# Performance work log

Measured on AMD Instinct MI355X. Metric: run time of the kernel, lower is better.

Reference implementation:

```python
import math
import jax, jax.numpy as jnp
from jax import lax
import numpy as np

D_MODEL = 1024
BATCH = 1
SEQ = 16384
DEPTH = 1

EPS = 1e-6
SSM_WIDTH = 512
SSM_GROUP = 16
SSM_GROUPS = SSM_WIDTH // SSM_GROUP
SSM_STATE = 64
DT_MIN = 1e-3
DT_MAX = 1e-1
NSA_HEADS = 8
NSA_KV_HEADS = 2
GQA_RATIO = NSA_HEADS // NSA_KV_HEADS
HEAD_DIM = 64
NSA_WIDTH = NSA_HEADS * HEAD_DIM
KV_WIDTH = NSA_KV_HEADS * HEAD_DIM
CMP_LEN = 32
CMP_STRIDE = 16
CMP_HIDDEN = 256
SLC_LEN = 64
N_SEL = 16
N_LOCAL = 2
WINDOW = 512
Q_BLOCK = 128
BIG = 1e4
REL_BUCKETS = 32
REL_MAX_DIST = 128
D_FF = -(-8 * D_MODEL // (3 * 256)) * 256

IN_SIZES = [SSM_WIDTH, NSA_WIDTH] + [KV_WIDTH] * 6 + [3 * NSA_HEADS, 2 * D_MODEL]
IN_COLS = sum(IN_SIZES)
IN_SPLITS = [int(v) for v in np.cumsum(IN_SIZES)[:-1]]


def rmsnorm(x, g):
    x32 = x.astype(jnp.float32)
    y = x32 * lax.rsqrt(jnp.mean(x32 * x32, axis=-1, keepdims=True) + EPS)
    return (y * g.astype(jnp.float32)).astype(x.dtype)


def masked_softmax(logits, mask):
    l = jnp.where(mask, logits.astype(jnp.float32), -1e30)
    m = jnp.max(l, axis=-1, keepdims=True)
    p = jnp.exp(l - m) * mask
    return p / jnp.maximum(jnp.sum(p, axis=-1, keepdims=True), 1e-30)


def t5_bucket(dist):
    n = jnp.maximum(dist, 0)
    max_exact = REL_BUCKETS // 2
    nf = jnp.maximum(n, 1).astype(jnp.float32)
    large = max_exact + (jnp.log(nf / max_exact) / math.log(REL_MAX_DIST / max_exact)
                         * (REL_BUCKETS - max_exact)).astype(jnp.int32)
    large = jnp.minimum(large, REL_BUCKETS - 1)
    return jnp.where(n < max_exact, n, large)


def head_bias(rel_bias, dist):
    b = rel_bias.astype(jnp.float32)[t5_bucket(dist)]
    b = b.reshape(dist.shape + (NSA_KV_HEADS, GQA_RATIO))
    return jnp.transpose(b, (2, 3, 0, 1))


def s5_mixer(u, a_re, a_im, log_dt, b_re, b_im, c_re, c_im, d, w_glu):
    bsz, s, _ = u.shape
    f32 = jnp.float32
    lam = lax.complex(a_re.astype(f32), a_im.astype(f32))
    dt = jnp.exp(log_dt.astype(f32))[:, None]
    lam_bar = jnp.exp(lam * dt)
    b = lax.complex(b_re.astype(f32), b_im.astype(f32))
    b_bar = ((lam_bar - 1.0) / lam)[..., None] * b
    c = lax.complex(c_re.astype(f32), c_im.astype(f32))
    ug = u.astype(f32).reshape(bsz, s, SSM_GROUPS, SSM_GROUP)
    bu = jnp.einsum("bsgc,gpc->bsgp", ug.astype(jnp.complex64), b_bar)
    a = jnp.broadcast_to(lam_bar, bu.shape)

    def combine(e1, e2):
        a1, x1 = e1
        a2, x2 = e2
        return a1 * a2, a2 * x1 + x2

    _, states = lax.associative_scan(combine, (a, bu), axis=1)
    y = jnp.einsum("bsgp,gcp->bsgc", states, c).real \
        + d.astype(f32).reshape(SSM_GROUPS, SSM_GROUP) * ug
    y = y.reshape(bsz, s, SSM_WIDTH).astype(u.dtype)
    z = jax.nn.gelu(y)
    return z * jax.nn.sigmoid(z @ w_glu)


def compress(k, pos, w1, w2):
    bsz, s = k.shape[0], k.shape[1]
    n_cmp = (s - CMP_LEN) // CMP_STRIDE + 1
    idx = np.arange(n_cmp)[:, None] * CMP_STRIDE + np.arange(CMP_LEN)[None, :]
    blocks = k[:, idx] + pos[None, None, :, None, :]
    blocks = jnp.transpose(blocks, (0, 1, 3, 2, 4)).reshape(bsz, n_cmp, NSA_KV_HEADS, CMP_LEN * HEAD_DIM)
    return jax.nn.gelu(blocks @ w1) @ w2


def nsa_mixer(q, kc, vc, ks, vs, kw, vw, gates, rel_bias):
    bsz, s = q.shape[0], q.shape[1]
    n_cmp = kc.shape[1]
    n_slc = s // SLC_LEN
    n_sel = min(N_SEL, n_slc)
    n_qblk = s // Q_BLOCK
    cmp_end = jnp.asarray(np.arange(n_cmp) * CMP_STRIDE + CMP_LEN - 1, dtype=jnp.int32)
    ratio = SLC_LEN // CMP_STRIDE
    front = CMP_LEN // CMP_STRIDE - 1
    w_ov = [float(v) for v in np.convolve(np.ones(ratio), np.ones(CMP_LEN // CMP_STRIDE))]
    back = ratio * n_slc + len(w_ov) - 1 - front - n_cmp
    ks_t = jnp.transpose(ks.reshape(bsz, n_slc, SLC_LEN, NSA_KV_HEADS, HEAD_DIM), (0, 3, 1, 2, 4))
    vs_t = jnp.transpose(vs.reshape(bsz, n_slc, SLC_LEN, NSA_KV_HEADS, HEAD_DIM), (0, 3, 1, 2, 4))
    pad_w = ((0, 0), (WINDOW, 0), (0, 0), (0, 0))
    kw_pad = jnp.pad(kw, pad_w)
    vw_pad = jnp.pad(vw, pad_w)
    tab_t = rel_bias.astype(jnp.float32).T.reshape(NSA_KV_HEADS, GQA_RATIO, REL_BUCKETS)
    bi = jnp.arange(bsz).reshape(bsz, 1, 1, 1)
    gi = jnp.arange(NSA_KV_HEADS).reshape(1, NSA_KV_HEADS, 1, 1)
    gi6 = jnp.arange(NSA_KV_HEADS).reshape(1, NSA_KV_HEADS, 1, 1, 1, 1)
    ri6 = jnp.arange(GQA_RATIO).reshape(1, 1, GQA_RATIO, 1, 1, 1)
    blk = jnp.arange(n_slc)

    def block(i):
        s0 = i * Q_BLOCK
        t = s0 + jnp.arange(Q_BLOCK)
        qb = lax.dynamic_slice_in_dim(q, s0, Q_BLOCK, axis=1)
        gb = lax.dynamic_slice_in_dim(gates, s0, Q_BLOCK, axis=1)
        dist_c = t[:, None] - cmp_end[None, :]
        logit_c = jnp.einsum("bqgrd,bngd->bgrqn", qb, kc) + head_bias(rel_bias, dist_c)
        p_c = masked_softmax(logit_c, dist_c >= 0)
        o_c = jnp.einsum("bgrqn,bngd->bqgrd", p_c.astype(vc.dtype), vc)
        imp = jnp.pad(p_c.sum(axis=2), ((0, 0), (0, 0), (0, 0), (front, back)))
        p_slc = sum(w_ov[o] * imp[..., o:o + ratio * n_slc:ratio] for o in range(len(w_ov)))
        cur = t // SLC_LEN
        valid = blk[None, :] <= cur[:, None]
        forced = valid & ((blk[None, :] == 0) | (blk[None, :] >= cur[:, None] - (N_LOCAL - 1)))
        score = jnp.where(forced, BIG, jnp.where(valid, p_slc, -BIG))
        _, sel = lax.top_k(score, n_sel)
        ks_g = ks_t[bi, gi, sel]
        vs_g = vs_t[bi, gi, sel]
        pos_s = sel[..., None] * SLC_LEN + jnp.arange(SLC_LEN)
        dist_s = t[None, None, :, None, None] - pos_s
        bias_s = tab_t[gi6, ri6, t5_bucket(dist_s)[:, :, None]]
        logit_s = jnp.einsum("bqgrd,bgqksd->bgrqks", qb, ks_g) + bias_s
        kflat = n_sel * SLC_LEN
        p_s = masked_softmax(logit_s.reshape(bsz, NSA_KV_HEADS, GQA_RATIO, Q_BLOCK, kflat),
                             (dist_s >= 0).reshape(bsz, NSA_KV_HEADS, 1, Q_BLOCK, kflat))
        o_s = jnp.einsum("bgrqk,bgqkd->bqgrd", p_s.astype(vs.dtype),
                         vs_g.reshape(bsz, NSA_KV_HEADS, Q_BLOCK, kflat, HEAD_DIM))
        kwb = lax.dynamic_slice_in_dim(kw_pad, s0, WINDOW + Q_BLOCK, axis=1)
        vwb = lax.dynamic_slice_in_dim(vw_pad, s0, WINDOW + Q_BLOCK, axis=1)
        pos_w = s0 - WINDOW + jnp.arange(WINDOW + Q_BLOCK)
        dist_w = t[:, None] - pos_w[None, :]
        mask_w = (dist_w >= 0) & (dist_w < WINDOW) & (pos_w[None, :] >= 0)
        logit_w = jnp.einsum("bqgrd,bkgd->bgrqk", qb, kwb) + head_bias(rel_bias, dist_w)
        p_w = masked_softmax(logit_w, mask_w)
        o_w = jnp.einsum("bgrqk,bkgd->bqgrd", p_w.astype(vw.dtype), vwb)
        o = gb[..., 0:1] * o_c + gb[..., 1:2] * o_s + gb[..., 2:3] * o_w
        return o.reshape(bsz, Q_BLOCK, NSA_WIDTH)

    out = lax.map(block, jnp.arange(n_qblk))
    return jnp.transpose(out, (1, 0, 2, 3)).reshape(bsz, s, NSA_WIDTH)


def setup_inputs(seed: int = 0) -> dict:
    key = jax.random.key(seed)
    ks = jax.random.split(key, 32)
    nrm = lambda k, shape, scale: jax.random.normal(k, shape, jnp.float32) * scale
    L = DEPTH
    n_idx = jnp.arange(SSM_STATE, dtype=jnp.float32)
    return {
        "x": nrm(ks[0], (BATCH, SEQ, D_MODEL), 1.0),
        "norm_mix_g": 1.0 + nrm(ks[1], (L, D_MODEL), 0.01),
        "w_in": nrm(ks[2], (L, D_MODEL, IN_COLS), D_MODEL ** -0.5),
        "ssm_a_re": -0.5 + nrm(ks[3], (L, SSM_GROUPS, SSM_STATE), 0.01),
        "ssm_a_im": math.pi * n_idx + nrm(ks[4], (L, SSM_GROUPS, SSM_STATE), 0.01),
        "ssm_log_dt": jax.random.uniform(ks[5], (L, SSM_GROUPS), jnp.float32,
                                         math.log(DT_MIN), math.log(DT_MAX)),
        "ssm_b_re": nrm(ks[6], (L, SSM_GROUPS, SSM_STATE, SSM_GROUP), (2 * SSM_GROUP) ** -0.5),
        "ssm_b_im": nrm(ks[7], (L, SSM_GROUPS, SSM_STATE, SSM_GROUP), (2 * SSM_GROUP) ** -0.5),
        "ssm_c_re": nrm(ks[8], (L, SSM_GROUPS, SSM_GROUP, SSM_STATE), SSM_STATE ** -0.5),
        "ssm_c_im": nrm(ks[9], (L, SSM_GROUPS, SSM_GROUP, SSM_STATE), SSM_STATE ** -0.5),
        "ssm_d": nrm(ks[10], (L, SSM_WIDTH), 1.0),
        "ssm_w_glu": nrm(ks[11], (L, SSM_WIDTH, SSM_WIDTH), SSM_WIDTH ** -0.5),
        "w_up_ssm": nrm(ks[12], (L, SSM_WIDTH, D_MODEL), SSM_WIDTH ** -0.5),
        "cmp_pos_k": nrm(ks[13], (L, CMP_LEN, HEAD_DIM), 0.1),
        "cmp_pos_v": nrm(ks[14], (L, CMP_LEN, HEAD_DIM), 0.1),
        "cmp_w1_k": nrm(ks[15], (L, CMP_LEN * HEAD_DIM, CMP_HIDDEN), (CMP_LEN * HEAD_DIM) ** -0.5),
        "cmp_w2_k": nrm(ks[16], (L, CMP_HIDDEN, HEAD_DIM), CMP_HIDDEN ** -0.5),
        "cmp_w1_v": nrm(ks[17], (L, CMP_LEN * HEAD_DIM, CMP_HIDDEN), (CMP_LEN * HEAD_DIM) ** -0.5),
        "cmp_w2_v": nrm(ks[18], (L, CMP_HIDDEN, HEAD_DIM), CMP_HIDDEN ** -0.5),
        "rel_bias": nrm(ks[19], (REL_BUCKETS, NSA_HEADS), 0.5),
        "w_up_nsa": nrm(ks[20], (L, NSA_WIDTH, D_MODEL), NSA_WIDTH ** -0.5),
        "w_out": nrm(ks[21], (L, D_MODEL, D_MODEL), D_MODEL ** -0.5),
        "norm_ffn_g": 1.0 + nrm(ks[22], (L, D_MODEL), 0.01),
        "w_ffn_gate": nrm(ks[23], (L, D_MODEL, D_FF), D_MODEL ** -0.5),
        "w_ffn_up": nrm(ks[24], (L, D_MODEL, D_FF), D_MODEL ** -0.5),
        "w_ffn_down": nrm(ks[25], (L, D_FF, D_MODEL), D_FF ** -0.5),
        "norm_final_g": 1.0 + nrm(ks[26], (D_MODEL,), 0.01),
    }


def reference(x, norm_mix_g, w_in, ssm_a_re, ssm_a_im, ssm_log_dt, ssm_b_re, ssm_b_im,
              ssm_c_re, ssm_c_im, ssm_d, ssm_w_glu, w_up_ssm, cmp_pos_k, cmp_pos_v,
              cmp_w1_k, cmp_w2_k, cmp_w1_v, cmp_w2_v, rel_bias, w_up_nsa, w_out,
              norm_ffn_g, w_ffn_gate, w_ffn_up, w_ffn_down, norm_final_g):
    bsz, s, _ = x.shape
    kv_shape = (bsz, s, NSA_KV_HEADS, HEAD_DIM)
    for l in range(DEPTH):
        h = rmsnorm(x, norm_mix_g[l])
# ... rest of the reference not shown
```

## Files before the change

kernel.hip:

```cpp
#include <hip/hip_runtime.h>
#include <hip/hip_cooperative_groups.h>
#include <cstdio>
#include <cstdint>
namespace cg = cooperative_groups;

#ifndef MK_N_LAUNCHES
#define MK_N_LAUNCHES 1
#endif

namespace pg8 {
#define PG8_LAS __attribute__((address_space(3)))
typedef unsigned short bf16_t;
typedef short bf16x8 __attribute__((ext_vector_type(8)));
typedef float f32x4 __attribute__((ext_vector_type(4)));
typedef unsigned u32x4 __attribute__((ext_vector_type(4)));
constexpr int BM = 256, BK = 64, HALF = 128, HTB = HALF * BK * 2, STAGE_BYTES = 8 * HTB, NXCD = 8, WGM = 8;

__host__ __device__ __forceinline__ int lds_byte(int r, int c) { const int st = (r >> 4) * 2 + (c >> 5), rr = r & 15, cc = c & 31, ob = rr * 64 + cc * 2; return st * 1024 + (ob ^ (((ob >> 9) & 1) << 5)); }
__host__ __device__ __forceinline__ void stage_rc(int b, int& R, int& C) { const int st = b / 1024, sb = b % 1024, swz = sb ^ (((sb >> 9) & 1) << 5); R = (st >> 1) * 16 + swz / 64; C = (st & 1) * 32 + (swz % 64) / 2; }
__host__ __device__ __forceinline__ int perm32(int rho) { const int n = rho >> 4, i = rho & 15; return 8 * (i >> 2) + 4 * n + (i & 3); }

struct Unit { int pm, pn, ks, seg; };
struct Gemm { const bf16_t* A; const bf16_t* Bt; int M, N, K, ld; const bf16_t* A2; const bf16_t* Bt2; };

// ... 731 lines not shown
__device__ __forceinline__ void s_scores(const bf16x8 (&kf)[8], const bf16x8 q0, const bf16x8 q1, bool cst, float cbs, const LAS float* BT, int hd, int tt, int j, int q, float sub, f32x4 (&sa)[4]) {
    if (cst) {
#pragma unroll
        for (int mt = 0; mt < 4; ++mt) { const float ini = cbs - sub; sa[mt] = (f32x4){ini, ini, ini, ini}; } }
    else { const LAS float* xb = BT + hd * 256 + (191 - tt + 64 * j + 4 * q);
#pragma unroll
        for (int mt = 0; mt < 4; ++mt)
#pragma unroll
            for (int r = 0; r < 4; ++r) sa[mt][r] = xb[16 * mt + r] - sub; }
#pragma unroll
    for (int mt = 0; mt < 4; ++mt) { sa[mt] = MFMA16(kf[mt * 2], q0, sa[mt]); sa[mt] = MFMA16(kf[mt * 2 + 1], q1, sa[mt]); }
}
template <bool MASKED> __device__ __forceinline__ void s_softmax(f32x4 (&sa)[4], float& tm, float& ls) {
    tm = sa[0][0];
#pragma unroll
    for (int mt = 0; mt < 4; ++mt)
#pragma unroll
        for (int r = 0; r < 4; ++r) tm = fmaxf(tm, sa[mt][r]);
    tm = xmax32(xmax16(tm)); ls = 0.f;
#pragma unroll
    for (int mt = 0; mt < 4; ++mt)
#pragma unroll
        for (int r = 0; r < 4; ++r) { const float e = __builtin_amdgcn_exp2f(sa[mt][r] - tm); sa[mt][r] = (!MASKED || sa[mt][r] > -1e29f) ? e : 0.f; ls += sa[mt][r]; }
    ls = xsum32(xsum16(ls));
}
__device__ __forceinline__ void load_kf(const AttnPtrs& P, int lane, int j, bf16x8 (&kf)[8]) {
    const bf16* kp = P.KS + (size_t)(64 * j + (lane & 15)) * 64 + 8 * (lane >> 4);
#pragma unroll
    for (int mt = 0; mt < 4; ++mt) { kf[mt * 2] = *(const bf16x8*)(kp + (size_t)mt * 16 * 64); kf[mt * 2 + 1] = *(const bf16x8*)(kp + (size_t)mt * 16 * 64 + 32); }
}
__device__ __forceinline__ void load_vf(const AttnPtrs& P, int lane, int j, bf16x8 (&vf)[8]) {
    const bf16x8* vt = P.VTS + (size_t)j * 8 * 64 + lane;
#pragma unroll
    for (int e = 0; e < 8; ++e) vf[e] = vt[e * 64];
}
__device__ __forceinline__ void s_chunk(const bf16x8 (&kf)[8], const bf16x8 (&vf)[8], int j, int ch, int n, bool cst, float cbs, const LAS float* BT, const LAS unsigned short* list,
                                        const LAS unsigned char* qt, unsigned char* slab, int tile0, int c, int q, int hd, int hs) {
    const int sidx = 4 * ch + (c >> 2); const bool valid = sidx < n; const int sl = (int)list[j * 64 + (valid ? sidx : 0)]; const int tokl = sl / 13, r = tokl * 4 + hd;
    const LAS unsigned char* qr = qt + r * 128; const bf16x8 q0 = *(const LAS bf16x8*)(qr + ((q ^ (r & 7)) << 4)), q1 = *(const LAS bf16x8*)(qr + (((q + 4) ^ (r & 7)) << 4));
    float tm = ((const LAS float*)(qt + 65536))[r], ls; f32x4 sa[4]; bool second = false;
#pragma unroll 1
    for (;;) {
        s_scores(kf, q0, q1, cst, cbs, BT, hd, tile0 + tokl, j, q, tm, sa);
        if (second) { float mx = sa[0][0];
#pragma unroll
            for (int mt = 0; mt < 4; ++mt)
#pragma unroll
                for (int r4 = 0; r4 < 4; ++r4) mx = fmaxf(mx, sa[mt][r4]);
            mx = xmax32(xmax16(mx)); tm += mx;
#pragma unroll
            for (int mt = 0; mt < 4; ++mt)
#pragma unroll
                for (int r4 = 0; r4 < 4; ++r4) sa[mt][r4] -= mx; }
        ls = 0.f;
#pragma unroll
        for (int mt = 0; mt < 4; ++mt)
#pragma unroll
            for (int r4 = 0; r4 < 4; ++r4) { sa[mt][r4] = __builtin_amdgcn_exp2f(sa[mt][r4]); ls += sa[mt][r4]; }
        ls = xsum32(xsum16(ls));
        if (second || !__any(!(ls < 1e30f))) break;
        second = true; }
    const bf16x8 p0 = pack8(sa[0][0], sa[0][1], sa[0][2], sa[0][3], sa[1][0], sa[1][1], sa[1][2], sa[1][3]), p1 = pack8(sa[2][0], sa[2][1], sa[2][2], sa[2][3], sa[3][0], sa[3][1], sa[3][2], sa[3][3]);
    unsigned char* po = slab + ((size_t)(sl * 4 + hd) * 64 + 16 * q) * 2;
    unsigned pw[8];
#pragma unroll
    for (int dt = 0; dt < 4; ++dt) { f32x4 oa = {0.f, 0.f, 0.f, 0.f}; oa = MFMA16(vf[dt * 2], p0, oa); oa = MFMA16(vf[dt * 2 + 1], p1, oa); pw[2 * dt] = cvt_pk_bf16(oa[0], oa[1]); pw[2 * dt + 1] = cvt_pk_bf16(oa[2], oa[3]); }
    if (valid) { *(v4u*)po = (v4u){pw[0], pw[1], pw[2], pw[3]}; *(v4u*)(po + 16) = (v4u){pw[4], pw[5], pw[6], pw[7]}; }
    if (valid && q == 0) *(f32x2*)(slab + PML_OFF + (size_t)(sl * 4 + hd) * 8) = (f32x2){tm, ls};
}
__device__ __forceinline__ void attn_stageB(const AttnPtrs& P, int lane, int wave, int tile0, int g, LAS unsigned char* lds, unsigned char* slab) {
    const int T = tile0 >> 6, c = lane & 15, q = lane >> 4, hd = c & 3, hs = g * 4 + hd;
    if (T <= 15) return;
    LAS unsigned* cnt = (LAS unsigned*)(lds + AT_CNT); const LAS unsigned short* list = (const LAS unsigned short*)(lds + AT_LIST); const LAS float* BT = (const LAS float*)(lds + AT_BT);
    const LAS unsigned char* qt = lds + AT_SC;
    const float cbs = BT[hd * 256 + 64];
#define GRAB_ISSUE(tv) { tv = 0; if (lane == 0) tv = (int)__hip_atomic_fetch_add(&cnt[0], 1u, __ATOMIC_RELAXED, __HIP_MEMORY_SCOPE_WORKGROUP); }
#define GRAB_TAKE(tv, jv, nv) { jv = (int)__builtin_amdgcn_readfirstlane(tv) + 1; nv = 0; if (jv <= T - 2) nv = (int)__builtin_amdgcn_readfirstlane((int)cnt[jv]); }
    bf16x8 KA[8], VA[8], KB[8], VB[8];
    int jc, nc, jn, nn;
    { int t0_, t1_; GRAB_ISSUE(t0_) GRAB_ISSUE(t1_) GRAB_TAKE(t0_, jc, nc) if (jc > T - 2) return; GRAB_TAKE(t1_, jn, nn) }
    load_kf(P, lane, jc, KA); load_vf(P, lane, jc, VA);
    load_kf(P, lane, min(jn, T - 2), KB); load_vf(P, lane, min(jn, T - 2), VB);
#define BSTEP(KX, VX) { int t2_; GRAB_ISSUE(t2_) \
        { const bool cst = (jc <= T - 3);        \
          if (nc > 0) s_chunk(KX, VX, jc, 0, nc, cst, cbs, BT, list, qt, slab, tile0, c, q, hd, hs); \
          if (nc > 4) s_chunk(KX, VX, jc, 1, nc, cst, cbs, BT, list, qt, slab, tile0, c, q, hd, hs); \
          if (nc > 8) { _Pragma("unroll 1") for (int ch = 2; 4 * ch < nc; ++ch) s_chunk(KX, VX, jc, ch, nc, cst, cbs, BT, list, qt, slab, tile0, c, q, hd, hs); } } \
        int j2_, n2_; GRAB_TAKE(t2_, j2_, n2_) \
        load_kf(P, lane, min(j2_, T - 2), KX); load_vf(P, lane, min(j2_, T - 2), VX); \
        jc = jn; nc = nn; jn = j2_; nn = n2_; }
    do { BSTEP(KA, VA) BSTEP(KB, VB) } while (jc <= T - 2);
#undef BSTEP
#undef GRAB_ISSUE
#undef GRAB_TAKE
}
struct SState { float M, L; f32x4 O[4]; };
__device__ __forceinline__ void s_merge(SState& st, float m, float l, const f32x4 (&o)[4]) {
    const float mn = fmaxf(st.M, m), a0 = __builtin_amdgcn_exp2f(st.M - mn), a1 = __builtin_amdgcn_exp2f(m - mn);
    st.L = st.L * a0 + l * a1; st.M = mn;
#pragma unroll
    for (int dt = 0; dt < 4; ++dt) st.O[dt] = st.O[dt] * a0 + o[dt] * a1;
}
__device__ __forceinline__ void attn_stageC_forced(const AttnPtrs& P, int lane, int wave, int tile0, int g, LAS unsigned char* lds, SState (&st)[2]) {
    const int T = tile0 >> 6, c = lane & 15, q = lane >> 4, hd = c & 3, hs = g * 4 + hd; const LAS float* BT = (const LAS float*)(lds + AT_BT); const float cbs = BT[hd * 256 + 64];
    bf16x8 q0[2], q1[2];
#pragma unroll
    for (int k = 0; k < 2; ++k) { const int tt = tile0 + 8 * wave + 4 * k + (c >> 2); q0[k] = *(const bf16x8*)(P.Q + (size_t)tt * 512 + hs * 64 + 8 * q); q1[k] = *(const bf16x8*)(P.Q + (size_t)tt * 512 + hs * 64 + 32 + 8 * q);
        st[k].M = -1e30f; st[k].L = 0.f;
#pragma unroll
        for (int dt = 0; dt < 4; ++dt) st[k].O[dt] = (f32x4){0.f, 0.f, 0.f, 0.f}; }
    const int nf = T <= 15 ? T + 1 : 3;
    auto fblk = [&](int it) -> int { return T <= 15 ? it : (it == 0 ? 0 : (it == 1 ? T - 1 : T)); };
    bf16x8 kf[8], vf[8]; load_kf(P, lane, fblk(0), kf); load_vf(P, lane, fblk(0), vf);
#pragma unroll 1
    for (int it = 0; it < nf; ++it) { const int j = fblk(it);
        bf16x8 kn[8]; load_kf(P, lane, fblk(min(it + 1, nf - 1)), kn);
        const bool cst = (j <= T - 3);
#pragma unroll
        for (int k = 0; k < 2; ++k) { const int tt = tile0 + 8 * wave + 4 * k + (c >> 2);
            f32x4 sa[4]; s_scores(kf, q0[k], q1[k], cst, cbs, BT, hd, tt, j, q, 0.f, sa);
            float tm, ls; s_softmax<true>(sa, tm, ls);
            const bf16x8 p0 = pack8(sa[0][0], sa[0][1], sa[0][2], sa[0][3], sa[1][0], sa[1][1], sa[1][2], sa[1][3]), p1 = pack8(sa[2][0], sa[2][1], sa[2][2], sa[2][3], sa[3][0], sa[3][1], sa[3][2], sa[3][3]);
            f32x4 ob[4];
#pragma unroll
            for (int dt = 0; dt < 4; ++dt) { ob[dt] = (f32x4){0.f, 0.f, 0.f, 0.f}; ob[dt] = MFMA16(vf[dt * 2], p0, ob[dt]); ob[dt] = MFMA16(vf[dt * 2 + 1], p1, ob[dt]); }
            s_merge(st[k], tm, ls, ob); }
#pragma unroll
        for (int e = 0; e < 8; ++e) kf[e] = kn[e];
        if (it + 1 < nf) load_vf(P, lane, fblk(it + 1), vf);
    }
}
__device__ __forceinline__ void attn_stageC_forced_lds(const AttnPtrs& P, int lane, int wave, int tile0, int g, LAS unsigned char* lds, SState (&st)[2]) {
    const int T = tile0 >> 6, c = lane & 15, q = lane >> 4, hd = c & 3, hs = g * 4 + hd; const LAS float* BT = (const LAS float*)(lds + AT_BT); const float cbs = BT[hd * 256 + 64];
    bf16x8 q0[2], q1[2];
#pragma unroll
    for (int k = 0; k < 2; ++k) { const int r = (8 * wave + 4 * k + (c >> 2)) * 4 + hd; const LAS unsigned char* qr = lds + AT_SC + r * 128;
        q0[k] = *(const LAS bf16x8*)(qr + ((q ^ (r & 7)) << 4)); q1[k] = *(const LAS bf16x8*)(qr + (((q + 4) ^ (r & 7)) << 4));
        st[k].M = -1e30f; st[k].L = 0.f;
#pragma unroll
        for (int dt = 0; dt < 4; ++dt) st[k].O[dt] = (f32x4){0.f, 0.f, 0.f, 0.f}; }
#pragma unroll
    for (int it = 0; it < 3; ++it) { const int j = it == 0 ? 0 : (it == 1 ? T - 1 : T); const LAS unsigned char* fb = lds + (it == 2 ? AT_TILE : AT_SC + 32768 + 16384 * it);
        bf16x8 kf[8], vf[8];
#pragma unroll
        for (int mt = 0; mt < 4; ++mt) { const int row = 16 * mt + c; kf[mt * 2] = *(const LAS bf16x8*)(fb + row * 128 + ((q ^ (row & 7)) << 4)); kf[mt * 2 + 1] = *(const LAS bf16x8*)(fb + row * 128 + (((q + 4) ^ (row & 7)) << 4)); }
#pragma unroll
        for (int e = 0; e < 8; ++e) vf[e] = *(const LAS bf16x8*)(fb + 8192 + (e * 64 + lane) * 16);
        const bool cst = (it == 0);
#pragma unroll
        for (int k = 0; k < 2; ++k) { const int tt = tile0 + 8 * wave + 4 * k + (c >> 2);
            f32x4 sa[4]; s_scores(kf, q0[k], q1[k], cst, cbs, BT, hd, tt, j, q, 0.f, sa);
            float tm, ls; s_softmax<true>(sa, tm, ls);
            const bf16x8 p0 = pack8(sa[0][0], sa[0][1], sa[0][2], sa[0][3], sa[1][0], sa[1][1], sa[1][2], sa[1][3]), p1 = pack8(sa[2][0], sa[2][1], sa[2][2], sa[2][3], sa[3][0], sa[3][1], sa[3][2], sa[3][3]);
            f32x4 ob[4];
#pragma unroll
            for (int dt = 0; dt < 4; ++dt) { ob[dt] = (f32x4){0.f, 0.f, 0.f, 0.f}; ob[dt] = MFMA16(vf[dt * 2], p0, ob[dt]); ob[dt] = MFMA16(vf[dt * 2 + 1], p1, ob[dt]); }
            s_merge(st[k], tm, ls, ob); } }
}
__device__ __forceinline__ void attn_stageC_merge(const AttnPtrs& P, int lane, int wave, int tile0, int g, LAS unsigned char* lds, const unsigned char* slab, SState (&st)[2]) {
    const int T = tile0 >> 6, c = lane & 15, q = lane >> 4, hd = c & 3, hs = g * 4 + hd;
#pragma unroll
    for (int k = 0; k < 2; ++k) { const int tok = 8 * wave + 4 * k + (c >> 2), tt = tile0 + tok;
        if (T > 15) {
#pragma unroll
            for (int b0 = 0; b0 < 13; b0 += 13) {
                f32x2 mlv[13]; v4u ow[13][2];
#pragma unroll
                for (int bb = 0; bb < 13; ++bb) if (b0 + bb < 13) { const int sl = tok * 13 + b0 + bb;
                    mlv[bb] = *(const f32x2*)(slab + PML_OFF + (size_t)(sl * 4 + hd) * 8);
                    const unsigned char* po = slab + ((size_t)(sl * 4 + hd) * 64 + 16 * q) * 2; ow[bb][0] = *(const v4u*)po; ow[bb][1] = *(const v4u*)(po + 16); }
#pragma unroll
                for (int bb = 0; bb < 13; ++bb) if (b0 + bb < 13) { f32x4 ob[4];
                    ob[0] = (f32x4){bflo(ow[bb][0].x), bfhi(ow[bb][0].x), bflo(ow[bb][0].y), bfhi(ow[bb][0].y)}; ob[1] = (f32x4){bflo(ow[bb][0].z), bfhi(ow[bb][0].z), bflo(ow[bb][0].w), bfhi(ow[bb][0].w)};
                    ob[2] = (f32x4){bflo(ow[bb][1].x), bfhi(ow[bb][1].x), bflo(ow[bb][1].y), bfhi(ow[bb][1].y)}; ob[3] = (f32x4){bflo(ow[bb][1].z), bfhi(ow[bb][1].z), bflo(ow[bb][1].w), bfhi(ow[bb][1].w)};
                    s_merge(st[k], mlv[bb].x, mlv[bb].y, ob); } } }
        const float g1 = bf2f(P.GN[(size_t)tt * 32 + hs * 3 + 1]) / fmaxf(st[k].L, 1e-30f);
        LAS unsigned char* park = lds + AT_PARK + ((tok * 4 + hd) * 64 + 4 * q) * 2;
#pragma unroll
        for (int dt = 0; dt < 4; ++dt) { const unsigned long long w = *(const LAS unsigned long long*)(park + dt * 32); const unsigned lo = (unsigned)w, hw = (unsigned)(w >> 32);
            const unsigned o0 = cvt_pk_bf16(bflo(lo) + g1 * st[k].O[dt][0], bfhi(lo) + g1 * st[k].O[dt][1]), o1 = cvt_pk_bf16(bflo(hw) + g1 * st[k].O[dt][2], bfhi(hw) + g1 * st[k].O[dt][3]);
            *(LAS unsigned long long*)(park + dt * 32) = (unsigned long long)o0 | ((unsigned long long)o1 << 32); } }
    LDS_WAIT();
#pragma unroll
    for (int e = 0; e < 4; ++e) { const int idx = lane + 64 * e, tokl = idx >> 5, piece = idx & 31;
        *(v4u*)((unsigned char*)P.O + (size_t)(tile0 + 8 * wave + tokl) * 1024 + g * 512 + piece * 16) = *(const LAS v4u*)(lds + AT_PARK + (8 * wave + tokl) * 512 + piece * 16); }
    LDS_WAIT();
}
__device__ __forceinline__ void attn_tile(const Frame& F, unsigned char* ws, const float* pbias, int tile, int g, unsigned soff) {
    int lane = F.lane; asm volatile("" : "+v"(lane));
    const int wave = F.wave, tile0 = tile * 64, T = tile; LAS unsigned char* lds = F.lds;
    if (F.tid < 256) ((LAS unsigned*)(lds + AT_CNT))[F.tid] = 0u;
    {   LAS float* BT = (LAS float*)(lds + AT_BT);
        for (int i = F.tid; i < 4 * 256; i += NWAVES * 64) { const int hh = i >> 8, d = 191 - (i & 255); float v = -1e30f;
            if (d >= 0) { const int dd = min(d, 127); int bk = dd; if (dd >= 16) { bk = 16 + (int)(logf((float)dd * (1.0f / 16.0f)) / 2.0794415416798357f * 16.0f); if (bk > 31) bk = 31; }
                v = pbias[bk * 8 + g * 4 + hh] * 1.4426950408889634f; }
            BT[i] = v; } }
    __syncthreads();
    AttnPtrs P;
    {   const bf16* KVH = (const bf16*)(ws + WS_KVH);
        P.Q = (const bf16*)(ws + WS_Q); P.KCB = (const bf16*)(ws + WS_KCB) + (size_t)g * 1024 * 64; P.VTC = (const bf16x8*)(ws + WS_VTC) + (size_t)g * 32 * 4 * 64;
        P.KW = KVH + (size_t)(8 + g) * S * 64; P.VTW = (const bf16x8*)(ws + WS_VTW) + (size_t)g * 512 * 4 * 64; P.GN = (const bf16*)(ws + WS_GN);
        P.KS = nullptr; P.VTS = nullptr; P.O = nullptr; }
    attn_stageA(P, lane, wave, tile0, g, lds);
    __syncthreads();
    unsigned char* ws2 = ws;
    {   const bf16* KVH = (const bf16*)(ws2 + WS_KVH);
        P.Q = (const bf16*)(ws2 + WS_Q); P.KS = KVH + (size_t)(4 + g) * S * 64; P.VTS = (const bf16x8*)(ws2 + WS_VTS) + (size_t)g * 256 * 8 * 64; P.GN = (const bf16*)(ws2 + WS_GN); P.O = (bf16*)(ws2 + WS_O);
        P.KCB = nullptr; P.VTC = nullptr; P.KW = nullptr; P.VTW = nullptr; }
    unsigned char* slab = ((blockIdx.x < 128) ? (unsigned char*)F.out : ws2 + WS_PSLAB) + soff;
    if (T > 15) {
        LAS unsigned* cnt = (LAS unsigned*)(lds + AT_CNT); LAS unsigned short* list = (LAS unsigned short*)(lds + AT_LIST); const LAS int* sel = (const LAS int*)(lds + AT_SEL);
        const int tok = F.tid >> 3;
        v4u qv[4];
#pragma unroll
        for (int e = 0; e < 4; ++e) { const int idx = F.tid + 512 * e, row = idx >> 3, piece = idx & 7; qv[e] = *(const v4u*)((const unsigned char*)P.Q + (size_t)(tile0 + (row >> 2)) * 1024 + g * 512 + (row & 3) * 128 + piece * 16); }
#pragma unroll
        for (int e = 0; e < 2; ++e) { const int b = (F.tid & 7) * 2 + e;
            if (b >= 3) { const int j = sel[tok * 16 + b]; const unsigned pos = __hip_atomic_fetch_add(&cnt[j], 1u, __ATOMIC_RELAXED, __HIP_MEMORY_SCOPE_WORKGROUP); list[j * 64 + pos] = (unsigned short)(tok * 13 + b - 3); } }
#pragma unroll
        for (int e = 0; e < 4; ++e) { const int idx = F.tid + 512 * e, row = idx >> 3, piece = idx & 7; *(LAS v4u*)(lds + AT_SC + row * 128 + ((piece ^ (row & 7)) << 4)) = qv[e]; }
        {   v4u fk[3], fv[3];
#pragma unroll
            for (int e = 0; e < 3; ++e) { const int j = e == 0 ? 0 : (e == 1 ? T - 1 : T); fk[e] = *(const v4u*)((const unsigned char*)P.KS + (size_t)j * 8192 + F.tid * 16); fv[e] = *(const v4u*)((const unsigned char*)P.VTS + (size_t)j * 8192 + F.tid * 16); }
            const int row = F.tid >> 3, piece = F.tid & 7;
#pragma unroll
            for (int e = 0; e < 3; ++e) { LAS unsigned char* fb = lds + (e == 2 ? AT_TILE : AT_SC + 32768 + 16384 * e); *(LAS v4u*)(fb + row * 128 + ((piece ^ (row & 7)) << 4)) = fk[e]; *(LAS v4u*)(fb + 8192 + F.tid * 16) = fv[e]; } }
        __syncthreads(); }
    SState st[2];
    if (T > 15) { attn_stageC_forced_lds(P, lane, wave, tile0, g, lds, st);
        if (lane < 16) {
#pragma unroll
            for (int k = 0; k < 2; ++k) ((LAS float*)(lds + AT_SC + 65536))[(8 * wave + 4 * k + (lane >> 2)) * 4 + (lane & 3)] = st[k].M; }
        __syncthreads(); }
    else attn_stageC_forced(P, lane, wave, tile0, g, lds, st);
    attn_stageB(P, lane, wave, tile0, g, lds, slab);
    asm volatile("s_waitcnt vmcnt(0)" ::: "memory");
    __syncthreads();
    __builtin_amdgcn_fence(__ATOMIC_ACQUIRE, "agent");
    attn_stageC_merge(P, lane, wave, tile0, g, lds, slab, st);
    __syncthreads();
}

#define XB_TMO      128
#define XB_XCNT(j)  (256  + 64 * (j))
#define XB_XSUB(j)  (1280 + 64 * (j))
#define XB_XGEN(j)  (2304 + 64 * (j))
#define XB_TOP      3328
#define XB_TOPGEN   3392
#define XCD_BAR_WORDS 3456
#define XB_SPIN_CAP (1u << 22)
__device__ __forceinline__ unsigned xb_ld(unsigned* p)              { return __hip_atomic_load(p, __ATOMIC_RELAXED, __HIP_MEMORY_SCOPE_AGENT); }
__device__ __forceinline__ unsigned xb_add(unsigned* p, unsigned v) { return __hip_atomic_fetch_add(p, v, __ATOMIC_RELAXED, __HIP_MEMORY_SCOPE_AGENT); }
__device__ __forceinline__ unsigned xb_xcc_id() { return (unsigned)__builtin_amdgcn_s_getreg((3 << 11) | 20) & 0xFu; }
#define XB_SPIN(cond, bar) do { unsigned _sp = 0; while (cond) { __builtin_amdgcn_s_sleep(1); \
    if ((++_sp & 255u) == 0u) { if (xb_ld(&(bar)[XB_TMO])) break; if (_sp > XB_SPIN_CAP) { atomicAdd(&(bar)[XB_TMO], 1u); break; } } } } while (0)
struct XcdBarrier { unsigned* bar; unsigned x; volatile LAS unsigned* st; };
__device__ __forceinline__ XcdBarrier xcd_barrier_post(unsigned* bar, volatile LAS unsigned* st) {
    XcdBarrier b; b.bar = bar; b.x = xb_xcc_id(); b.st = st;
    if (threadIdx.x == 0) (void)xb_add(&bar[XB_XCNT(b.x)], 1u);
    return b;
}
__device__ __forceinline__ void xcd_barrier_complete(unsigned* bar, unsigned x, unsigned& nloc, unsigned& nx) {
    const unsigned G = gridDim.x * gridDim.y * gridDim.z;
    unsigned sum, cnt, mine, sp = 0u;
    for (;;) {
        sum = 0u; cnt = 0u; mine = 0u;
#pragma unroll
        for (unsigned j = 0; j < 16; ++j) { const unsigned c = xb_ld(&bar[XB_XCNT(j)]); sum += c; cnt += (c > 0u) ? 1u : 0u; mine = (j == x) ? c : mine; }
        if (sum == G) break;
        __builtin_amdgcn_s_sleep(1);
        if ((++sp & 255u) == 0u) { if (xb_ld(&bar[XB_TMO])) break; if (sp > XB_SPIN_CAP) { atomicAdd(&bar[XB_TMO], 1u); break; } }
    }
    nloc = mine > 0u ? mine : 1u; nx = cnt > 0u ? cnt : 1u;
}
__device__ __forceinline__ void xcd_barrier(const XcdBarrier& b) {
    asm volatile("s_waitcnt vmcnt(0)" ::: "memory");
    __syncthreads();
    if (threadIdx.x == 0) {
        unsigned* bar = b.bar;
        __builtin_amdgcn_s_waitcnt(0);
        unsigned nloc = b.st[0], nx = b.st[1];
        if (nloc == 0u) { xcd_barrier_complete(bar, b.x, nloc, nx); b.st[0] = nloc; b.st[1] = nx; }
        const unsigned old = xb_add(&bar[XB_XSUB(b.x)], 1u);
        const unsigned gen = old / nloc;
        if (old + 1u == (gen + 1u) * nloc) {
            __builtin_amdgcn_fence(__ATOMIC_RELEASE, "agent");
            asm volatile("s_waitcnt vmcnt(0)" ::: "memory");
            const unsigned og = xb_add(&bar[XB_TOP], 1u);
            const unsigned tg = og / nx;
            if (og + 1u == (tg + 1u) * nx) xb_add(&bar[XB_TOPGEN], 1u);
            else XB_SPIN(xb_ld(&bar[XB_TOPGEN]) == tg, bar);
            __builtin_amdgcn_fence(__ATOMIC_ACQUIRE, "agent");
            xb_add(&bar[XB_XGEN(b.x)], 1u);
            asm volatile("s_waitcnt vmcnt(0)" ::: "memory");
        } else {
            XB_SPIN(xb_ld(&bar[XB_XGEN(b.x)]) == gen, bar);
            __builtin_amdgcn_fence(__ATOMIC_ACQUIRE, "agent");
            asm volatile("s_waitcnt vmcnt(0)" ::: "memory");
        }
    }
    __syncthreads();
}

__global__ void __launch_bounds__(NWAVES * 64, 2) mk_fwd(Args args) {
    extern __shared__ __attribute__((aligned(16))) unsigned char lds_raw[];
    Frame F;
    F.lds = (LAS unsigned char*)lds_raw;
#define REFRESH() do { int t_ = threadIdx.x; asm volatile("" : "+v"(t_)); F.tid = t_; F.lane = t_ & 63; F.wave = __builtin_amdgcn_readfirstlane(t_ >> 6); F.gw = blockIdx.x * NWAVES + F.wave; } while (0)
    F.G = gridDim.x; F.ngw = F.G * NWAVES; REFRESH();
    F.out = args.out; F.ws = args.ws;
    const int lo = args.ph_lo, hi = args.ph_hi;
#define IN(k) (lo <= (k) && (k) < hi)
#ifndef USE_CG_SYNC
#define USE_CG_SYNC 0
#endif
    volatile LAS unsigned* bst = (volatile LAS unsigned*)(F.lds + LDS_BYTES - 64);
    if (F.tid < 16) bst[F.tid] = 0u;
    __syncthreads();
    XcdBarrier gbar; gbar.bar = (unsigned*)(F.ws + WS_CTL); gbar.x = 0; gbar.st = bst;
    if (!USE_CG_SYNC && hi - lo > 1) gbar = xcd_barrier_post((unsigned*)(F.ws + WS_CTL), bst);
#define SEAM(k) do { if (IN(k) && IN((k) + 1)) { if (USE_CG_SYNC) cg::this_grid().sync(); else xcd_barrier(gbar); } } while (0)
    unsigned char* ws = F.ws;
    if (IN(0)) { REFRESH(); p0_prologue(F, args); }
    SEAM(0);
    if (IN(1)) { REFRESH();
        pg8::Gemm g{(const bf16*)(ws + WS_XN), (const bf16*)(ws + WS_WIN), S, NPJ, 1024, 1024}; pg8::StaticOrder So; So.init(S, NPJ, F.G, (int)blockIdx.x);
        EpiProj E{(bf16*)(ws + WS_U), (bf16*)(ws + WS_Q), (bf16*)(ws + WS_KVH), (bf16*)(ws + WS_G), (bf16*)(ws + WS_GN)};
        pg8::gemm_phase<EpiProj, pg8::StaticOrder>(F.lds, g, So, E);
    }
    SEAM(1);
    if (IN(2)) { REFRESH();
        for (int u = F.gw; u < 64 * 32; u += F.ngw) s5_unit<false>(F, args, u >> 5, u & 31, F.lds + F.wave * 16384, F.lds + 131072 + F.wave * 2048);
        __syncthreads();
        pg8::Gemm g{(const bf16*)(ws + WS_KVH), (const bf16*)(ws + WS_WC1), 4096, 1024, 1024 / CMP_KS, 1024}; pg8::CmpOrder So{F.G, (int)blockIdx.x, CMP_KS};
        EpiCmp E{F.out};
        pg8::gemm_phase<EpiCmp, pg8::CmpOrder>(F.lds, g, So, E);
    }
    SEAM(2);
    if (IN(3)) { REFRESH();
        for (int u = F.gw; u < 64 * 32; u += F.ngw) s5_unit<true>(F, args, u >> 5, u & 31, F.lds + F.wave * 16384, F.lds + 131072 + F.wave * 2048);
        for (int u0 = 0; u0 < 4 * 1024; u0 += F.ngw) { const int u = u0 + F.gw; const int kvb = (u0 + (int)blockIdx.x * NWAVES) >> 11;
            __syncthreads();
            { const float* w2 = kvb ? args.in[18] : args.in[16]; LAS f32x4* wd = (LAS f32x4*)(F.lds + 8 * 2048); for (int e = F.tid; e < 256 * 64 / 4; e += NWAVES * 64) wd[e] = ((const f32x4*)w2)[e]; }
            __syncthreads();
            if (u < 4 * 1024) { const int kvg = u >> 10, n = u & 1023; cmp_l2_unit(F, args, kvg >> 1, kvg & 1, n, (LAS float*)(F.lds + F.wave * 2048), (const LAS float*)(F.lds + 8 * 2048)); } }
        __syncthreads();
        for (int u = F.gw; u < 2 * 512; u += F.ngw) vtw_item(F, u >> 9, u & 511, (LAS unsigned short*)(F.lds + 81920 + F.wave * 8192));
        for (int u = F.gw; u < 2 * 256; u += F.ngw) vts_item(F, u >> 8, u & 255, (LAS unsigned short*)(F.lds + 81920 + F.wave * 8192));
    }
    SEAM(3);
    if (IN(4)) { REFRESH();
        for (int u = blockIdx.x; u < 256; u += F.G) {
#pragma unroll 1
            for (int g = 0; g < 2; ++g) { const int ta = ((u & 7) << 5) | (u >> 3);
                const int tile = g ? 255 - ta : ta;
                const unsigned soff = (unsigned)__builtin_amdgcn_readfirstlane((int)((blockIdx.x & 127u) * (unsigned)PSLAB));
                attn_tile(F, ws, args.in[19], tile, g, soff); } }
    }
    SEAM(4);
    if (IN(5)) { REFRESH();
        pg8::Gemm g{(const bf16*)(ws + WS_Z), (const bf16*)(ws + WS_WGLU), S, 512, 512, 512}; pg8::StaticOrder So; So.init(S, 512, F.G, (int)blockIdx.x);
        EpiGlu E{(const bf16*)(ws + WS_Z), (bf16*)(ws + WS_ZG)};
        pg8::gemm_phase<EpiGlu, pg8::StaticOrder>(F.lds, g, So, E);
    }
    SEAM(5);
    if (IN(6)) { REFRESH();
        pg8::TwoSegOrder So; So.init(S, 1024, F.G, (int)blockIdx.x);
        pg8::Gemm g{(const bf16*)(ws + WS_ZG), (const bf16*)(ws + WS_WA), S, 1024, 512, 512, (const bf16*)(ws + WS_O), (const bf16*)(ws + WS_WB)}; EpiMix2 E{(const bf16*)(ws + WS_G), (bf16*)(ws + WS_MIX)};
        pg8::gemm_phase<EpiMix2, pg8::TwoSegOrder>(F.lds, g, So, E);
    }
    SEAM(6);
    if (IN(7)) { REFRESH();
        pg8::Gemm g{(const bf16*)(ws + WS_MIX), (const bf16*)(ws + WS_WOUT), S, 1024, 1024, 1024}; pg8::StaticOrder So; So.init(S, 1024, F.G, (int)blockIdx.x);
        EpiResNorm E{args.in[0], F.out, (bf16*)(ws + WS_XN), (float*)(ws + WS_SSP), (LAS float*)(F.lds + pg8::STAGE_BYTES)};
        pg8::gemm_phase<EpiResNorm, pg8::StaticOrder>(F.lds, g, So, E);
    }
    SEAM(7);
    if (IN(9)) { REFRESH();
        pg8::Gemm g{(const bf16*)(ws + WS_XN), (const bf16*)(ws + WS_WGU), S, 2 * DFF, 1024, 1024}; pg8::StaticOrder So; So.init(S, 2 * DFF, F.G, (int)blockIdx.x);
        EpiFfn E{(bf16*)(ws + WS_H), (const float*)(ws + WS_SSP)};
        pg8::gemm_phase<EpiFfn, pg8::StaticOrder>(F.lds, g, So, E);
    }
    SEAM(9);
    if (IN(10)) { REFRESH();
        pg8::Gemm g{(const bf16*)(ws + WS_H), (const bf16*)(ws + WS_WD), S, 1024, DFF, DFF}; pg8::StaticOrder So; So.init(S, 1024, F.G, (int)blockIdx.x);
        EpiRes E{F.out, F.out};
        pg8::gemm_phase<EpiRes, pg8::StaticOrder>(F.lds, g, So, E);
    }
    SEAM(10);
    if (IN(11)) { REFRESH(); for (int m = F.gw; m < S; m += F.ngw) rms_row_f32(F.out + (size_t)m * DM, args.in[26], F.lane); }
#undef IN
#undef SEAM
}

extern "C" void kernel_launch(void* const* d_in, const int* in_sizes, int n_in, void* d_out, int out_size, void* d_ws, size_t ws_size, hipStream_t stream) {
    static int grid = 0;
    if (grid == 0) {
        if (n_in != 27 || out_size != S * DM || ws_size < WS_END) { fprintf(stderr, "kernel_launch: unexpected shapes (n_in %d out %d ws %zu)\n", n_in, out_size, ws_size); grid = -1; return; }
        int dev = 0, cus = 0, per_cu = 0;
        if (hipGetDevice(&dev) != hipSuccess || hipDeviceGetAttribute(&cus, hipDeviceAttributeMultiprocessorCount, dev) != hipSuccess) { grid = -1; return; }
        if (hipFuncSetAttribute((const void*)mk_fwd, hipFuncAttributeMaxDynamicSharedMemorySize, LDS_BYTES) != hipSuccess) { fprintf(stderr, "kernel_launch: hipFuncSetAttribute failed\n"); grid = -1; return; }
        if (hipOccupancyMaxActiveBlocksPerMultiprocessor(&per_cu, (const void*)mk_fwd, NWAVES * 64, LDS_BYTES) != hipSuccess || per_cu < 1) { fprintf(stderr, "kernel_launch: occupancy query says %d\n", per_cu); per_cu = 1; }
        (void)hipGetLastError();
        grid = cus * (per_cu < 1 ? 1 : 1);
    }
    if (grid < 0) return;
    if (hipMemsetAsync((char*)d_ws + WS_CTL, 0, 16384, stream) != hipSuccess) { fprintf(stderr, "kernel_launch: hipMemsetAsync failed\n"); return; }
    Args a{};
    for (int i = 0; i < 27; ++i) a.in[i] = (const float*)d_in[i];
    a.out = (float*)d_out; a.ws = (unsigned char*)d_ws;
    if (MK_N_LAUNCHES == 1) {
        a.ph_lo = 0; a.ph_hi = NPH;
        void* kargs[] = {&a};
        hipError_t e = hipLaunchCooperativeKernel((const void*)mk_fwd, dim3(grid), dim3(NWAVES * 64), kargs, LDS_BYTES, stream);
        if (e != hipSuccess) fprintf(stderr, "kernel_launch: cooperative launch failed: %s (grid %d)\n", hipGetErrorString(e), grid);
    } else {
        for (int ph = 0; ph < NPH; ++ph) { a.ph_lo = ph; a.ph_hi = ph + 1; hipLaunchKernelGGL(mk_fwd, dim3(grid), dim3(NWAVES * 64), LDS_BYTES, stream, a); }
    }
}
```

Measured before the change: 1.023 ms.

## Fuse final RMSNorm into FFN down-projection GEMM epilogue

Adds an epilogue for the last GEMM that adds the residual, computes per-row partial sums of squares, and publishes them to a workspace buffer. Tiles of the same row block then meet at a per-row-block spin counter and apply the final RMSNorm before storing. This removes a grid-wide barrier and a separate pass that re-reads the output. It runs only when the grid has exactly 256 blocks and relies on all four column tiles of a row block being resident at once, so it risks deadlock or stalls from the spin-wait.

Measured after the change: 1.006 ms. No clear change (-1.7%).

```diff
diff --git a/kernel.hip b/kernel.hip
--- a/kernel.hip
+++ b/kernel.hip
@@ -1057,6 +1057,43 @@
     __syncthreads();
 }
 
+struct EpiResFinal {
+    static constexpr bool PERM = false;
+    const float* base; float* out; const float* gain; float* RS; unsigned* ctl; LAS float* part;
+    __device__ __forceinline__ void operator()(f32x4 (&acc)[2][2][4][2], const pg8::Unit& u, int wr, int wc, int fr, int fq) const {
+        using namespace pg8;
+        const int row0 = u.pm * BM + wr * 64 + fr, col0 = u.pn * BM + wc * 32 + 4 * fq;
+#pragma unroll
+        for (int ai = 0; ai < 2; ++ai)
+#pragma unroll
+            for (int m = 0; m < 4; ++m) { const size_t off = (size_t)(row0 + ai * HALF + m * 16) * 1024 + col0; float ss = 0.f;
+#pragma unroll
+                for (int bj = 0; bj < 2; ++bj)
+#pragma unroll
+                    for (int n = 0; n < 2; ++n) { const f32x4 b = *(const f32x4*)(base + off + bj * HALF + n * 16); acc[ai][bj][m][n] += b; const f32x4 x2 = acc[ai][bj][m][n];
+                        ss += (x2[0] * x2[0] + x2[1] * x2[1]) + (x2[2] * x2[2] + x2[3] * x2[3]); }
+                ss += __shfl_xor(ss, 16); ss += __shfl_xor(ss, 32);
+                if (fq == 0) part[(ai * HALF + wr * 64 + m * 16 + fr) * 4 + wc] = ss; }
+        asm volatile("s_waitcnt lgkmcnt(0)" ::: "memory"); __builtin_amdgcn_s_barrier(); asm volatile("" ::: "memory");
+        if (threadIdx.x < 256) { const f32x4 p = *(const LAS f32x4*)(part + threadIdx.x * 4); __hip_atomic_store(&RS[(size_t)(u.pm * BM + threadIdx.x) * 4 + u.pn], (p[0] + p[1]) + (p[2] + p[3]), __ATOMIC_RELAXED, __HIP_MEMORY_SCOPE_AGENT); }
+        asm volatile("s_waitcnt vmcnt(0)" ::: "memory"); __builtin_amdgcn_s_barrier();
+        if (threadIdx.x == 0) { xb_add(&ctl[3840 + u.pm], 1u); XB_SPIN(xb_ld(&ctl[3840 + u.pm]) < 4u, ctl); }
+        asm volatile("s_waitcnt vmcnt(0) lgkmcnt(0)" ::: "memory"); __builtin_amdgcn_s_barrier(); asm volatile("" ::: "memory");
+#pragma unroll
+        for (int ai = 0; ai < 2; ++ai)
+#pragma unroll
+            for (int m = 0; m < 4; ++m) { const int row = row0 + ai * HALF + m * 16; const size_t off = (size_t)row * 1024 + col0;
+                float rs[4];
+#pragma unroll
+                for (int k = 0; k < 4; ++k) rs[k] = __hip_atomic_load(&RS[(size_t)row * 4 + k], __ATOMIC_RELAXED, __HIP_MEMORY_SCOPE_AGENT);
+                const float rstd = 1.0f / sqrtf(((rs[0] + rs[1]) + (rs[2] + rs[3])) * (1.f / 1024.f) + 1e-6f);
+#pragma unroll
+                for (int bj = 0; bj < 2; ++bj)
+#pragma unroll
+                    for (int n = 0; n < 2; ++n) { const f32x4 gq = *(const f32x4*)(gain + col0 + bj * HALF + n * 16); *(f32x4*)(out + off + bj * HALF + n * 16) = acc[ai][bj][m][n] * rstd * gq; } }
+    }
+};
+
 __global__ void __launch_bounds__(NWAVES * 64, 2) mk_fwd(Args args) {
     extern __shared__ __attribute__((aligned(16))) unsigned char lds_raw[];
     Frame F;
@@ -1137,13 +1174,16 @@
         pg8::gemm_phase<EpiFfn, pg8::StaticOrder>(F.lds, g, So, E);
     }
     SEAM(9);
+    const bool fuse_final = (F.G == 256) && IN(10) && IN(11);
     if (IN(10)) { REFRESH();
         pg8::Gemm g{(const bf16*)(ws + WS_H), (const bf16*)(ws + WS_WD), S, 1024, DFF, DFF}; pg8::StaticOrder So; So.init(S, 1024, F.G, (int)blockIdx.x);
-        EpiRes E{F.out, F.out};
-        pg8::gemm_phase<EpiRes, pg8::StaticOrder>(F.lds, g, So, E);
-    }
+        if (fuse_final) { EpiResFinal E{F.out, F.out, args.in[26], (float*)(ws + WS_SSP), (unsigned*)(ws + WS_CTL), (LAS float*)(F.lds + pg8::STAGE_BYTES)}; pg8::gemm_phase<EpiResFinal, pg8::StaticOrder>(F.lds, g, So, E); }
+        else { EpiRes E{F.out, F.out}; pg8::gemm_phase<EpiRes, pg8::StaticOrder>(F.lds, g, So, E); }
+    }
+    if (!fuse_final) {
     SEAM(10);
     if (IN(11)) { REFRESH(); for (int m = F.gw; m < S; m += F.ngw) rms_row_f32(F.out + (size_t)m * DM, args.in[26], F.lane); }
+    }
 #undef IN
 #undef SEAM
 }
```
